# Kernel tuning notes

Measured on AMD Instinct MI355X. Metric: run time of the kernel, lower is better.

Reference implementation:

```python
import jax
import jax.numpy as jnp
from jax import lax
import numpy as np

D_MODEL = 1024
BATCH = 32
SEQ = 2048
DEPTH = 2

CTX_LEN = 256
GRID_W = 64
ROPE_THETA = 10000.0
RMS_EPS = 1e-6
QBLK = 128
NEG_INF = -1e30
N_BRANCH = 3

MLA_HEADS = 8
MLA_NOPE = 64
MLA_ROPE = 32
MLA_V = 64
MLA_Q_RANK = 384
MLA_KV_RANK = 256
MLA_WIDTH = MLA_HEADS * MLA_V
MLA_SCALE = (MLA_NOPE + MLA_ROPE) ** -0.5

SWA_HEADS = 8
SWA_KV_HEADS = 2
SWA_GROUP = SWA_HEADS // SWA_KV_HEADS
SWA_HEAD_DIM = 64
SWA_WIDTH = SWA_HEADS * SWA_HEAD_DIM
SWA_KV_WIDTH = SWA_KV_HEADS * SWA_HEAD_DIM
WINDOW = 128
SWA_BAND = QBLK + 2 * WINDOW
SWA_SCALE = SWA_HEAD_DIM ** -0.5

AX_HEADS = 8
AX_KV_HEADS = 2
AX_GROUP = AX_HEADS // AX_KV_HEADS
AX_HEAD_DIM = 64
AX_WIDTH = AX_HEADS * AX_HEAD_DIM
AX_KV_WIDTH = AX_KV_HEADS * AX_HEAD_DIM
AX_SCALE = AX_HEAD_DIM ** -0.5

KV_SPLITS = (MLA_KV_RANK, MLA_ROPE, SWA_KV_WIDTH, SWA_KV_WIDTH, AX_KV_WIDTH, AX_KV_WIDTH)
Q_SPLITS = (MLA_Q_RANK, SWA_WIDTH, AX_WIDTH, MLA_WIDTH, SWA_WIDTH, AX_WIDTH, N_BRANCH * D_MODEL)
KV_COLS = sum(KV_SPLITS)
IN_WIDTH = KV_COLS + sum(Q_SPLITS)


def _split(t, sizes):
    offs = np.cumsum(sizes)[:-1].tolist()
    return jnp.split(t, offs, axis=-1)


def rmsnorm(x, w):
    xf = x.astype(jnp.float32)
    y = xf * lax.rsqrt(jnp.mean(xf * xf, axis=-1, keepdims=True) + RMS_EPS)
    return (y * w.astype(jnp.float32)).astype(x.dtype)


def rope_1d(x, pos):
    d = x.shape[-1]
    T = x.shape[1]
    freqs = ROPE_THETA ** (-jnp.arange(0, d, 2, dtype=jnp.float32) / d)
    ang = pos.astype(jnp.float32)[:, None] * freqs[None, :]
    bshape = (T,) + (1,) * (x.ndim - 3) + (d // 2,)
    cos = jnp.cos(ang).reshape(bshape)
    sin = jnp.sin(ang).reshape(bshape)
    xf = x.astype(jnp.float32)
    x1, x2 = xf[..., : d // 2], xf[..., d // 2:]
    return jnp.concatenate([x1 * cos - x2 * sin, x1 * sin + x2 * cos], axis=-1).astype(x.dtype)


def rope_axial(x, pos_row, pos_col):
    h = x.shape[-1] // 2
    return jnp.concatenate([rope_1d(x[..., :h], pos_row), rope_1d(x[..., h:], pos_col)], axis=-1)


def _rope_fn(pos):
    if pos is None:
        return lambda t: t
    return lambda t: rope_axial(t, pos[0], pos[1])


def attend(q, k, v, scale, mask=None, sink=None):
    s = jnp.einsum('bqhgd,bkhd->bhgqk', q.astype(jnp.float32), k.astype(jnp.float32)) * scale
    if mask is not None:
        s = jnp.where(mask, s, NEG_INF)
    if sink is not None:
        sk = jnp.broadcast_to(sink.astype(jnp.float32)[None, :, :, None, None], s.shape[:-1] + (1,))
        p = jax.nn.softmax(jnp.concatenate([s, sk], axis=-1), axis=-1)[..., :-1]
    else:
        p = jax.nn.softmax(s, axis=-1)
    o = jnp.einsum('bhgqk,bkhd->bqhgd', p, v.astype(jnp.float32))
    return o.astype(v.dtype)


def dense_latent_attention(q, k, v, k_ctx, v_ctx, scale):
    B, T, Hkv, G, Dk = q.shape
    nb = T // QBLK
    kk = jnp.concatenate([k_ctx, k], axis=1)
    vv = jnp.concatenate([v_ctx, v], axis=1)
    qb = jnp.moveaxis(q.reshape(B, nb, QBLK, Hkv, G, Dk), 1, 0)
    ob = lax.map(lambda qi: attend(qi, kk, vv, scale), qb)
    return jnp.moveaxis(ob, 0, 1).reshape(B, T, Hkv, G, -1)


def window_latent_attention(q, k, v, k_ctx, v_ctx, sink, scale):
    B, T, Hkv, G, Dk = q.shape
    nb = T // QBLK
    Lc = k_ctx.shape[1]
    pad = ((0, 0), (WINDOW, WINDOW), (0, 0), (0, 0))
    kp = jnp.pad(k, pad)
    vp = jnp.pad(v, pad)
    qb = jnp.moveaxis(q.reshape(B, nb, QBLK, Hkv, G, Dk), 1, 0)
    k_off = jnp.arange(SWA_BAND, dtype=jnp.int32) - WINDOW
    rel = k_off[None, :] - jnp.arange(QBLK, dtype=jnp.int32)[:, None]
    local = jnp.abs(rel) <= WINDOW
    ctx_mask = jnp.ones((QBLK, Lc), dtype=bool)

    def block(args):
        i, qi = args
        start = i * QBLK
        kb = lax.dynamic_slice_in_dim(kp, start, SWA_BAND, axis=1)
        vb = lax.dynamic_slice_in_dim(vp, start, SWA_BAND, axis=1)
        k_abs = start + k_off
        valid = (k_abs >= 0) & (k_abs < T)
        mask = jnp.concatenate([ctx_mask, local & valid[None, :]], axis=1)
        kk = jnp.concatenate([k_ctx, kb], axis=1)
        vv = jnp.concatenate([v_ctx, vb], axis=1)
        return attend(qi, kk, vv, scale, mask=mask, sink=sink)

    ob = lax.map(block, (jnp.arange(nb, dtype=jnp.int32), qb))
    return jnp.moveaxis(ob, 0, 1).reshape(B, T, Hkv, G, -1)


def project_kv(p, lw, pos):
    B, T, _ = p.shape
    rope = _rope_fn(pos)
    ckv, kr, sk, sv, ak, av = _split(p, KV_SPLITS)
    kv_m = (rmsnorm(ckv, lw['mla_kv_norm']) @ lw['mla_w_ukv']).reshape(B, T, MLA_HEADS, MLA_NOPE + MLA_V)
    k_rope = rope(kr.reshape(B, T, 1, MLA_ROPE))
    k_m = jnp.concatenate([kv_m[..., :MLA_NOPE], jnp.broadcast_to(k_rope, (B, T, MLA_HEADS, MLA_ROPE))], axis=-1)
    v_m = kv_m[..., MLA_NOPE:]
    k_s = rope(sk.reshape(B, T, SWA_KV_HEADS, SWA_HEAD_DIM))
    v_s = sv.reshape(B, T, SWA_KV_HEADS, SWA_HEAD_DIM)
    k_a = rope(rmsnorm(ak.reshape(B, T, AX_KV_HEADS, AX_HEAD_DIM), lw['ax_k_norm']))
    v_a = av.reshape(B, T, AX_KV_HEADS, AX_HEAD_DIM)
    return k_m, v_m, k_s, v_s, k_a, v_a


def project_q(p, lw, pos):
    B, T, _ = p.shape
    rope = _rope_fn(pos)
    cq, sq, aq, z_m, z_s, z_a, g = _split(p, Q_SPLITS)
    q_m = (rmsnorm(cq, lw['mla_q_norm']) @ lw['mla_w_uq']).reshape(B, T, MLA_HEADS, 1, MLA_NOPE + MLA_ROPE)
    q_m = jnp.concatenate([q_m[..., :MLA_NOPE], rope(q_m[..., MLA_NOPE:])], axis=-1)
    q_s = rope(sq.reshape(B, T, SWA_KV_HEADS, SWA_GROUP, SWA_HEAD_DIM))
    q_a = rope(rmsnorm(aq.reshape(B, T, AX_KV_HEADS, AX_GROUP, AX_HEAD_DIM), lw['ax_q_norm']))
    return q_m, q_s, q_a, z_m, z_s, z_a, g


def merge_branches(o_m, o_s, o_a, z_m, z_s, z_a, g, lw):
    B, T = o_m.shape[:2]
    y_m = (o_m.reshape(B, T, MLA_WIDTH) * jax.nn.silu(z_m)) @ lw['w_o_mla']
    y_s = (o_s.reshape(B, T, SWA_WIDTH) * jax.nn.silu(z_s)) @ lw['w_o_swa']
    y_a = (o_a.reshape(B, T, AX_WIDTH) * jax.nn.silu(z_a)) @ lw['w_o_ax']
    g_m, g_s, g_a = jnp.split(g, N_BRANCH, axis=-1)
    y = jax.nn.sigmoid(g_m) * y_m + jax.nn.sigmoid(g_s) * y_s + jax.nn.sigmoid(g_a) * y_a
    return y @ lw['w_out']


def hybrid_layer(x, ctx, c, c_ctx, lw, pos, update_ctx):
    mod_x = jax.nn.silu(c) @ lw['ada_w'] + lw['ada_b']
    mod_c = jax.nn.silu(c_ctx) @ lw['ada_w'] + lw['ada_b']
    shift, scale, gate = jnp.split(mod_x[:, None, :], 3, axis=-1)
    c_shift, c_scale, c_gate = jnp.split(mod_c, 3, axis=-1)
    h = rmsnorm(x, lw['norm_w']) * (1 + scale) + shift
    hc = rmsnorm(ctx, lw['norm_w']) * (1 + c_scale) + c_shift

    p = h @ lw['w_in']
    k_m, v_m, k_s, v_s, k_a, v_a = project_kv(p[..., :KV_COLS], lw, pos)
    q_m, q_s, q_a, z_m, z_s, z_a, g = project_q(p[..., KV_COLS:], lw, pos)
    kc_m, vc_m, kc_s, vc_s, kc_a, vc_a = project_kv(hc @ lw['w_in'][:, :KV_COLS], lw, None)

    sink = lw['swa_sink'].reshape(SWA_KV_HEADS, SWA_GROUP)
    o_m = dense_latent_attention(q_m, k_m, v_m, kc_m, vc_m, MLA_SCALE)
    o_s = window_latent_attention(q_s, k_s, v_s, kc_s, vc_s, sink, SWA_SCALE)
    o_a = dense_latent_attention(q_a, k_a, v_a, kc_a, vc_a, AX_SCALE)
    x = x + gate * merge_branches(o_m, o_s, o_a, z_m, z_s, z_a, g, lw)

    if update_ctx:
        qc_m, qc_s, qc_a, zc_m, zc_s, zc_a, gc = project_q(hc @ lw['w_in'][:, KV_COLS:], lw, None)
        oc_m = attend(qc_m, kc_m, vc_m, MLA_SCALE)
        oc_s = attend(qc_s, kc_s, vc_s, SWA_SCALE, sink=sink)
        oc_a = attend(qc_a, kc_a, vc_a, AX_SCALE)
        ctx = ctx + c_gate * merge_branches(oc_m, oc_s, oc_a, zc_m, zc_s, zc_a, gc, lw)
    return x, ctx


def setup_inputs(seed: int = 0) -> dict:
    key = jax.random.key(seed)
    ks = jax.random.split(key, 20)
    D = D_MODEL
    f32 = jnp.float32

    def nrm(k, shape, scale):
        return jax.random.normal(k, shape, f32) * scale

    return {
        'x': nrm(ks[0], (BATCH, SEQ, D), 1.0),
        'c': nrm(ks[1], (BATCH, D), 1.0),
        'ctx': nrm(ks[2], (BATCH, CTX_LEN, D), 1.0),
        'c_ctx': nrm(ks[3], (D,), 1.0),
        'ada_w': nrm(ks[4], (DEPTH, D, 3 * D), 0.5 * D ** -0.5),
        'ada_b': nrm(ks[5], (DEPTH, 3 * D), 0.02),
        'norm_w': 1.0 + nrm(ks[6], (DEPTH, D), 0.1),
        'w_in': nrm(ks[7], (DEPTH, D, IN_WIDTH), D ** -0.5),
        'mla_q_norm': 1.0 + nrm(ks[8], (DEPTH, MLA_Q_RANK), 0.1),
        'mla_w_uq': nrm(ks[9], (DEPTH, MLA_Q_RANK, MLA_HEADS * (MLA_NOPE + MLA_ROPE)), MLA_Q_RANK ** -0.5),
        'mla_kv_norm': 1.0 + nrm(ks[10], (DEPTH, MLA_KV_RANK), 0.1),
        'mla_w_ukv': nrm(ks[11], (DEPTH, MLA_KV_RANK, MLA_HEADS * (MLA_NOPE + MLA_V)), MLA_KV_RANK ** -0.5),
        'swa_sink': nrm(ks[12], (DEPTH, SWA_HEADS), 0.5),
# ... rest of the reference not shown
```

## Files before the change

kernel.hip:

```cpp
#include <hip/hip_runtime.h>
#include <hip/hip_cooperative_groups.h>
#include <cstdio>
#include <cstdint>
namespace cg = cooperative_groups;

#ifndef MULTI_LAUNCH
#define MULTI_LAUNCH 0
#endif

#define LAS __attribute__((address_space(3)))
typedef unsigned short bf16_t;
typedef short bf16x8 __attribute__((ext_vector_type(8)));
typedef float f32x4 __attribute__((ext_vector_type(4)));
typedef unsigned u32x2 __attribute__((ext_vector_type(2)));
typedef unsigned u32x4 __attribute__((ext_vector_type(4)));

constexpr int DM = 1024, NBATCH = 32, SEQ = 2048, CTXL = 256, SROWS = CTXL + SEQ;
constexpr int NB = 16, NCHUNK = NBATCH / NB, R = NB * SROWS;
constexpr int INW = 6816, N1 = 27 * 256;
constexpr float EPS = 1e-6f;
constexpr float LOG2E = 1.4426950408889634f;
constexpr float QS64 = 0.125f * LOG2E;
constexpr float QS96 = 0.10206207261596575f * LOG2E;
constexpr int NPHASE = 1 + NCHUNK * 13;
// ... 223 lines not shown
            f32x4 w4[2][2];
#pragma unroll
            for (int bj = 0; bj < 2; ++bj)
#pragma unroll
                for (int n = 0; n < 2; ++n) w4[bj][n] = nrm ? *(const f32x4*)(nw + bj * 32 + n * 16 + 4 * fq) : (f32x4){1.f, 1.f, 1.f, 1.f};
#pragma unroll
            for (int ai = 0; ai < 2; ++ai)
#pragma unroll
                for (int m = 0; m < 4; ++m) {
                    const int rl = ai * 128 + wr * 64 + m * 16 + fr; const size_t row = (size_t)(row0 + rl);
                    f32x4 v[2][2];
#pragma unroll
                    for (int bj = 0; bj < 2; ++bj) { v[bj][0] = acc[ai][bj][m][0]; v[bj][1] = acc[ai][bj][m][1]; }
                    if (nrm) {
                        const float s = xsum4((sq4(v[0][0]) + sq4(v[0][1])) + (sq4(v[1][0]) + sq4(v[1][1])));
                        const float rn = __builtin_amdgcn_rsqf(s * (1.0f / 64.0f) + EPS);
#pragma unroll
                        for (int bj = 0; bj < 2; ++bj)
#pragma unroll
                            for (int n = 0; n < 2; ++n) v[bj][n] = v[bj][n] * rn * w4[bj][n];
                    }
                    if (!isctx) {
                        const int t = rr0 + rl - CTXL;
                        rot4(v[0][0], v[0][1], (float)(t >> 6), 4 * fq, FEXP16);
                        rot4(v[1][0], v[1][1], (float)(t & 63), 4 * fq, FEXP16);
                    }
#pragma unroll
                    for (int bj = 0; bj < 2; ++bj)
#pragma unroll
                        for (int n = 0; n < 2; ++n) st4(dst + row * ld + hcol + bj * 32 + n * 16 + 4 * fq, v[bj][n] * qs);
                    asm volatile("" ::: "memory");
                }
        } else if (ct == 4) {
#pragma unroll
            for (int ai = 0; ai < 2; ++ai) {
                bf16_t* vt = c.bp(ai ? OFF_VAT : OFF_VST) + ((size_t)(bl * 2 + wr) * 64) * SROWS + rr0;
#pragma unroll
                for (int m = 0; m < 4; ++m) {
                    const int d = m * 16 + fr;
#pragma unroll
                    for (int bj = 0; bj < 2; ++bj)
#pragma unroll
                        for (int n = 0; n < 2; ++n) st4(vt + (size_t)d * SROWS + bj * 128 + wc * 32 + n * 16 + 4 * fq, acc[ai][bj][m][n]);
                }
            }
        } else {
            const bool isz = ct < 15; bf16_t* dst = c.bp(isz ? OFF_Z : OFF_G); const int ld = isz ? 1536 : 3072; const int cb = (isz ? (ct - 9) : (ct - 15)) * 256;
            const float zsel = isz ? 1.0f : 0.f, gsel = isz ? 0.f : 1.0f;
#pragma unroll
            for (int ai = 0; ai < 2; ++ai)
#pragma unroll
                for (int m = 0; m < 4; ++m) {
                    const size_t row = (size_t)(row0 + ai * 128 + wr * 64 + m * 16 + fr);
#pragma unroll
                    for (int bj = 0; bj < 2; ++bj) {
                        f32x4 v0 = acc[ai][bj][m][0], v1 = acc[ai][bj][m][1];
#pragma unroll
                        for (int j = 0; j < 4; ++j) { v0[j] = __builtin_amdgcn_rcpf(1.0f + ex2(v0[j])) * (zsel * v0[j] + gsel); v1[j] = __builtin_amdgcn_rcpf(1.0f + ex2(v1[j])) * (zsel * v1[j] + gsel); }
                        st8(dst + row * ld + cb + bj * 128 + wc * 32 + 8 * fq, v0, v1);
                    }
                    asm volatile("" ::: "memory");
                }
        }
    }
};

struct SchedP3 {
    Cx c; int which, total, nrt;
    __device__ __forceinline__ SchedP3(const Cx& c_, int w) : c(c_), which(w) { nrt = (w == 1) ? 144 : (c_.l == 0 ? 144 : 128); total = nrt * (w ? 4 : 3); }
    __device__ __forceinline__ bool next(int i, Unit& u) const {
        const int L = i * c.G + c.vcu; if (L >= total) return false;
        const int nct = which ? 4 : 3; const int ri = L / nct, ct = L - ri * nct;
        int rt, isctx = 0;
        if (ri < 128) rt = (ri >> 3) * 9 + 1 + (ri & 7); else { rt = (ri - 128) * 9; isctx = 1; }
        if (which == 0) {
            u.a = (const char*)(c.ws() + OFF_CQ) + (size_t)rt * 256 * 384 * 2;
            u.b = (const char*)(c.ws() + OFF_W2A) + ((size_t)c.l * 768 + (size_t)ct * 256) * 384 * 2;
        } else {
            const char* arow = (const char*)(c.ws() + OFF_CKV) + (size_t)rt * 256 * 256 * 2;
            const char* wrow = (const char*)(c.ws() + OFF_W2B) + ((size_t)c.l * 1024 + (size_t)ct * 256) * 256 * 2;
            if (ct >= 2) { u.a = wrow; u.b = arow; } else { u.a = arow; u.b = wrow; }
        }
        u.p0 = rt * 256; u.p1 = ct; u.p2 = isctx; u.p3 = 0; return true;
    }
};
struct EpiP3 {
    Cx c; int which;
    __device__ __forceinline__ bool keep(const Unit&) const { return false; }
    __device__ __forceinline__ void operator()(AccRef acc, const Unit& u, int wr, int wc, int fr, int fq) const {
        const int row0 = u.p0, ct = u.p1; const bool isctx = u.p2 != 0;
        const int bl = row0 / SROWS, rr0 = row0 - bl * SROWS;
        const float* ss = c.fp(OFF_SS);
        if (which == 0) {
            bf16_t* qm = c.bp(OFF_QM);
#pragma unroll
            for (int ai = 0; ai < 2; ++ai) {
              float rsv[4];
#pragma unroll
              for (int m = 0; m < 4; ++m) {
                    const size_t row = (size_t)(row0 + ai * 128 + wr * 64 + m * 16 + fr);
                    const f32x4 s0 = *(const f32x4*)(ss + row * 20 + 8), s1 = *(const f32x4*)(ss + row * 20 + 12), s2 = *(const f32x4*)(ss + row * 20 + 16);
                    const float sum = ((s0[0] + s0[1]) + (s0[2] + s0[3])) + ((s1[0] + s1[1]) + (s1[2] + s1[3])) + ((s2[0] + s2[1]) + (s2[2] + s2[3]));
                    rsv[m] = __builtin_amdgcn_rsqf(sum * (1.0f / 384.0f) + EPS) * QS96;
              }
              asm volatile("" ::: "memory");
#pragma unroll
                for (int m = 0; m < 4; ++m) {
                    const int rl = ai * 128 + wr * 64 + m * 16 + fr; const size_t row = (size_t)(row0 + rl);
                    const float rs = rsv[m];
#pragma unroll
                    for (int bj = 0; bj < 2; ++bj) {
                        f32x4 v0 = acc[ai][bj][m][0] * rs, v1 = acc[ai][bj][m][1] * rs;
                        if (ct < 2) {
                            const int head = ct * 4 + bj * 2 + (wc >> 1), d = (wc & 1) * 32 + 4 * fq;
                            st4(qm + row * 768 + head * 96 + d, v0); st4(qm + row * 768 + head * 96 + d + 16, v1);
                        } else {
                            const int head = bj * 4 + wc;
                            if (!isctx) { const int t = rr0 + rl - CTXL; const float pos = (fq >> 1) ? (float)(t & 63) : (float)(t >> 6); rot4(v0, v1, pos, (4 * fq) & 7, FEXP8); }
                            st4(qm + row * 768 + head * 96 + 64 + 4 * fq, v0); st4(qm + row * 768 + head * 96 + 80 + 4 * fq, v1);
                        }
                    }
                }
              asm volatile("" ::: "memory");
            }
        } else if (ct < 2) {
            bf16_t* km = c.bp(OFF_KM);
#pragma unroll
            for (int ai = 0; ai < 2; ++ai) {
              float rsv[4];
#pragma unroll
              for (int m = 0; m < 4; ++m) {
                    const size_t row = (size_t)(row0 + ai * 128 + wr * 64 + m * 16 + fr);
                    const f32x4 s0 = *(const f32x4*)(ss + row * 20), s1 = *(const f32x4*)(ss + row * 20 + 4);
                    const float sum = ((s0[0] + s0[1]) + (s0[2] + s0[3])) + ((s1[0] + s1[1]) + (s1[2] + s1[3]));
                    rsv[m] = __builtin_amdgcn_rsqf(sum * (1.0f / 256.0f) + EPS);
              }
              asm volatile("" ::: "memory");
#pragma unroll
                for (int m = 0; m < 4; ++m) {
                    const int rl = ai * 128 + wr * 64 + m * 16 + fr; const size_t row = (size_t)(row0 + rl);
                    const float rs = rsv[m];
#pragma unroll
                    for (int bj = 0; bj < 2; ++bj) {
                        const int head = ct * 4 + bj * 2 + (wc >> 1), d = (wc & 1) * 32 + 4 * fq;
                        st4(km + row * 768 + head * 96 + d, acc[ai][bj][m][0] * rs); st4(km + row * 768 + head * 96 + d + 16, acc[ai][bj][m][1] * rs);
                    }
                }
              asm volatile("" ::: "memory");
            }
        } else {
#pragma unroll
            for (int bj = 0; bj < 2; ++bj)
#pragma unroll
                for (int n = 0; n < 2; ++n) {
                    const int tl = bj * 128 + wc * 32 + n * 16 + 4 * fq;
                    f32x4 rs;
#pragma unroll
                    for (int j = 0; j < 4; ++j) {
                        const size_t row = (size_t)(row0 + tl + j);
                        const f32x4 s0 = *(const f32x4*)(ss + row * 20), s1 = *(const f32x4*)(ss + row * 20 + 4);
                        const float sum = ((s0[0] + s0[1]) + (s0[2] + s0[3])) + ((s1[0] + s1[1]) + (s1[2] + s1[3]));
                        rs[j] = __builtin_amdgcn_rsqf(sum * (1.0f / 256.0f) + EPS);
                    }
#pragma unroll
                    for (int ai = 0; ai < 2; ++ai) {
                        bf16_t* vt = c.bp(OFF_VMT) + ((size_t)(bl * 8 + (ct - 2) * 4 + ai * 2 + wr) * 64) * SROWS + rr0 + tl;
#pragma unroll
                        for (int m = 0; m < 4; ++m) st4(vt + (size_t)(m * 16 + fr) * SROWS, acc[ai][bj][m][n] * rs);
                    }
                    asm volatile("" ::: "memory");
                }
        }
    }
};

struct SchedP5 {
    Cx c; int ntile;
    __device__ __forceinline__ SchedP5(const Cx& c_) : c(c_) { ntile = (c_.l == 0 ? 144 : 128) * 4; }
    __device__ __forceinline__ bool next(int i, Unit& u) const {
        const int it = i / 3, br = i - it * 3;
        const int L = it * c.G + c.vcu; if (L >= ntile) return false;
        const int ri = L >> 2, ct = L & 3; int rt;
        if (ri < 128) rt = (ri >> 3) * 9 + 1 + (ri & 7); else rt = (ri - 128) * 9;
        u.a = (const char*)(c.ws() + OFF_Z) + ((size_t)rt * 256 * 1536 + (size_t)br * 512) * 2;
        u.b = (const char*)(c.ws() + OFF_W3) + (((size_t)c.l * 3 + br) * 1024 + (size_t)ct * 256) * 512 * 2;
        u.p0 = rt * 256; u.p1 = ct; u.p2 = br; u.p3 = 0; return true;
    }
};
typedef f32x4 (&AccRefM)[2][2][4][2];
struct EpiP5 {
    Cx c;
    __device__ __forceinline__ bool keep(const Unit& u) const { return u.p2 < 2; }
    __device__ __forceinline__ void operator()(AccRefM acc, const Unit& u, int wr, int wc, int fr, int fq) const {
        const int row0 = u.p0, ct = u.p1, br = u.p2;
        bf16_t* y = c.bp(OFF_H); const bf16_t* g = c.bp(OFF_G);
#pragma unroll
        for (int ai = 0; ai < 2; ++ai) {
            u32x4 gw[4][2], hw[4][2];
#pragma unroll
            for (int m = 0; m < 4; ++m)
#pragma unroll
                for (int bj = 0; bj < 2; ++bj) {
                    const size_t row = (size_t)(row0 + ai * 128 + wr * 64 + m * 16 + fr); const int col = ct * 256 + bj * 128 + wc * 32 + 8 * fq;
                    gw[m][bj] = *(const u32x4*)(g + row * 3072 + br * 1024 + col);
                    if (br < 2) hw[m][bj] = *(const u32x4*)(g + row * 3072 + (br + 1) * 1024 + col);
                }
#pragma unroll
            for (int m = 0; m < 4; ++m)
#pragma unroll
                for (int bj = 0; bj < 2; ++bj) {
                    const u32x4 w = gw[m][bj];
                    f32x4 s0 = (f32x4){bflo(w.x), bfhi(w.x), bflo(w.y), bfhi(w.y)}, s1 = (f32x4){bflo(w.z), bfhi(w.z), bflo(w.w), bfhi(w.w)};
                    if (br < 2) {
                        const u32x4 v = hw[m][bj];
                        const f32x4 d0 = (f32x4){bflo(v.x), bfhi(v.x), bflo(v.y), bfhi(v.y)}, d1 = (f32x4){bflo(v.z), bfhi(v.z), bflo(v.w), bfhi(v.w)};
#pragma unroll
                        for (int j = 0; j < 4; ++j) { s0[j] *= __builtin_amdgcn_rcpf(fmaxf(d0[j], 1e-20f)); s1[j] *= __builtin_amdgcn_rcpf(fmaxf(d1[j], 1e-20f)); }
                        acc[ai][bj][m][0] = acc[ai][bj][m][0] * s0; acc[ai][bj][m][1] = acc[ai][bj][m][1] * s1;
                    } else {
                        const size_t row = (size_t)(row0 + ai * 128 + wr * 64 + m * 16 + fr); const int col = ct * 256 + bj * 128 + wc * 32 + 8 * fq;
                        st8(y + row * 1024 + col, acc[ai][bj][m][0] * s0, acc[ai][bj][m][1] * s1);
                    }
                }
            asm volatile("" ::: "memory");
        }
    }
};

struct SchedP6 {
    Cx c; int ntile;
    __device__ __forceinline__ SchedP6(const Cx& c_) : c(c_) { ntile = (c_.l == 0 ? 144 : 128) * 4; }
    __device__ __forceinline__ bool next(int i, Unit& u) const {
        const int L = i * c.G + c.vcu; if (L >= ntile) return false;
        const int ri = L >> 2, ct = L & 3; int rt, isctx = 0, grow;
        if (ri < 128) { rt = (ri >> 3) * 9 + 1 + (ri & 7); grow = (c.ch * NB + (ri >> 3)) * SEQ + (ri & 7) * 256; }
        else { rt = (ri - 128) * 9; isctx = 1; grow = (c.ch * NB + (ri - 128)) * CTXL; }
        u.a = (const char*)(c.ws() + OFF_H) + (size_t)rt * 256 * 1024 * 2;
        u.b = (const char*)(c.ws() + OFF_W4) + ((size_t)c.l * 1024 + (size_t)ct * 256) * 1024 * 2;
        u.p0 = rt * 256; u.p1 = ct; u.p2 = isctx; u.p3 = grow; return true;
    }
};
struct EpiP6 {
    Cx c;
    __device__ __forceinline__ bool keep(const Unit&) const { return false; }
    __device__ __forceinline__ void operator()(AccRef acc, const Unit& u, int wr, int wc, int fr, int fq) const {
        const int ct = u.p1; const bool isctx = u.p2 != 0; const int grow = u.p3;
        const float* src; float* dst; const float* gate;
        if (isctx) { src = c.p->ctx; dst = c.fp(OFF_CTX1); gate = c.fp(OFF_MODX) + ((size_t)c.l * 33 + 32) * 3072 + 2048; }
        else { src = (c.l == 0) ? c.p->x : c.p->out; dst = c.p->out; gate = c.fp(OFF_MODX) + ((size_t)c.l * 33 + (grow >> 11)) * 3072 + 2048; }
#pragma unroll
        for (int bj = 0; bj < 2; ++bj) {
            const int col = ct * 256 + bj * 128 + wc * 32 + 8 * fq;
            const f32x4 gt0 = *(const f32x4*)(gate + col), gt1 = *(const f32x4*)(gate + col + 4);
#pragma unroll
            for (int ai = 0; ai < 2; ++ai) {
                f32x4 xo[4][2];
#pragma unroll
                for (int m = 0; m < 4; ++m) {
                    const size_t row = (size_t)(grow + ai * 128 + wr * 64 + m * 16 + fr);
                    xo[m][0] = *(const f32x4*)(src + row * 1024 + col); xo[m][1] = *(const f32x4*)(src + row * 1024 + col + 4);
                }
#pragma unroll
                for (int m = 0; m < 4; ++m) {
                    const size_t row = (size_t)(grow + ai * 128 + wr * 64 + m * 16 + fr);
                    *(f32x4*)(dst + row * 1024 + col) = xo[m][0] + gt0 * acc[ai][bj][m][0];
                    *(f32x4*)(dst + row * 1024 + col + 4) = xo[m][1] + gt1 * acc[ai][bj][m][1];
                }
                asm volatile("" ::: "memory");
            }
        }
    }
};

constexpr int A_PV = 144, A_KB = 13312, A_STG = A_KB + 64 * A_PV;
template <int DK>
__device__ __forceinline__ void attn_unit(LAS unsigned char* lds, const bf16_t* __restrict__ Qp, int ldq, const bf16_t* __restrict__ Kp, int ldk,
                                          const bf16_t* __restrict__ VTp, bf16_t* Zp, int q0, int nq, int kb0, int kb1, bool swa, float m_init, float l_init_, const int tid, const bool grp = false, const float* sinkp = nullptr) {
    constexpr int KS = DK / 32, PK = DK * 2 + 16, KCH = DK / 8;
    const int wave = __builtin_amdgcn_readfirstlane(tid >> 6), lane = tid & 63, fr = lane & 15, fq = lane >> 4;
    const bool active = grp ? true : (wave * 64 < nq);
    const int qw = q0 + (grp ? (wave & 1) * 64 : wave * 64);
    if (grp) { Qp += (wave >> 1) * 64; Zp += (wave >> 1) * 64; }
    const float l_init = grp ? ex2(sinkp[wave >> 1] * LOG2E) : l_init_;
    constexpr int KSR = (DK == 96) ? 2 : KS;
    constexpr int QL_OFF = 2 * A_STG, QL_PITCH = 80;
    bf16x8 qf[4][KSR];
#pragma unroll
    for (int n = 0; n < 4; ++n)
#pragma unroll
        for (int ks = 0; ks < KSR; ++ks) qf[n][ks] = active ? *(const bf16x8*)(Qp + (size_t)(qw + n * 16 + fr) * ldq + ks * 32 + fq * 8) : (bf16x8){0, 0, 0, 0, 0, 0, 0, 0};
    LAS unsigned char* qlds = lds + QL_OFF + wave * (64 * QL_PITCH);
    if (DK == 96) {
#pragma unroll
        for (int n = 0; n < 4; ++n) {
            const bf16x8 t = active ? *(const bf16x8*)(Qp + (size_t)(qw + n * 16 + fr) * ldq + 64 + fq * 8) : (bf16x8){0, 0, 0, 0, 0, 0, 0, 0};
            *(LAS bf16x8*)(qlds + (n * 16 + fr) * QL_PITCH + fq * 16) = t;
        }
    }
    f32x4 O[4][4];
#pragma unroll
    for (int a = 0; a < 4; ++a)
#pragma unroll
        for (int b = 0; b < 4; ++b) O[a][b] = (f32x4){0.f, 0.f, 0.f, 0.f};
    constexpr bool LMF = true;
    float mrun[4], lrun[4]; f32x4 L5[4]; f32x4 negm[4];
    const bf16x8 ones = (bf16x8){0x3F80, 0x3F80, 0x3F80, 0x3F80, 0x3F80, 0x3F80, 0x3F80, 0x3F80};
#pragma unroll
    for (int n = 0; n < 4; ++n) { negm[n] = (f32x4){0.f, 0.f, 0.f, 0.f}; mrun[n] = 0.f; lrun[n] = (fq == 0) ? l_init : 0.f; L5[n] = (f32x4){l_init, l_init, l_init, l_init}; }
    const int nT = 4 + (kb1 - kb0);
    const int kr0 = tid / KCH, kc0 = tid - kr0 * KCH;
    const int t2 = tid + 512; const int kr1 = t2 / KCH, kc1 = t2 - kr1 * KCH;
    const bool k2 = (DK == 96) && (tid < 256);
    const int vr = tid >> 3, vc = tid & 7;
    bf16x8 kreg0, kreg1 = (bf16x8){0, 0, 0, 0, 0, 0, 0, 0}, vreg;
#define A_LOAD(i) do { const int _r0 = (((i) < 4) ? (i) : kb0 + ((i) - 4)) * 64; \
        kreg0 = *(const bf16x8*)(Kp + (size_t)(_r0 + kr0) * ldk + kc0 * 8); \
        if (k2) kreg1 = *(const bf16x8*)(Kp + (size_t)(_r0 + kr1) * ldk + kc1 * 8); \
        vreg = *(const bf16x8*)(VTp + (size_t)vr * SROWS + _r0 + vc * 8); } while (0)
#define A_STORE(buf) do { LAS unsigned char* _b = lds + (buf) * A_STG; \
        *(LAS bf16x8*)(_b + kr0 * PK + kc0 * 16) = kreg0; \
        if (k2) *(LAS bf16x8*)(_b + kr1 * PK + kc1 * 16) = kreg1; \
        *(LAS bf16x8*)(_b + A_KB + vr * A_PV + vc * 16) = vreg; } while (0)
    A_LOAD(0); A_STORE(0);
    __syncthreads();
    for (int i = 0; i < nT; ++i) {
        if (i + 1 < nT) A_LOAD(i + 1);
        const int kt = (i < 4) ? i : kb0 + (i - 4);
        const bool lat = i >= 4;
        const int kl = (kt - 4) * 64, tqw = qw - CTXL;
        bool doit = active;
        if (swa && lat) { if (kl + 63 < tqw - 128 || kl > tqw + 191) doit = false; }
        if (doit) {
            const LAS unsigned char* kbuf = lds + (i & 1) * A_STG; const LAS unsigned char* vbuf = kbuf + A_KB;
#pragma unroll 1
            for (int half = 0; half < 2; ++half) {
                f32x4 S[2][4];
#pragma unroll
                for (int m = 0; m < 2; ++m)
#pragma unroll
                    for (int n = 0; n < 4; ++n) { S[m][n] = negm[n]; }
                const LAS unsigned char* kb = kbuf + (half * 32 + fr) * PK + fq * 16;
#pragma unroll
                for (int ks = 0; ks < KS; ++ks) {
                    const bf16x8 k0 = *(const LAS bf16x8*)(kb + ks * 64);
                    const bf16x8 k1 = *(const LAS bf16x8*)(kb + 16 * PK + ks * 64);
#pragma unroll
                    for (int n = 0; n < 4; ++n) {
                        bf16x8 qv;
                        if (ks < KSR) qv = qf[n][ks < KSR ? ks : 0]; else qv = *(const LAS bf16x8*)(qlds + (n * 16 + fr) * QL_PITCH + fq * 16);
                        S[0][n] = __builtin_amdgcn_mfma_f32_16x16x32_bf16(k0, qv, S[0][n], 0, 0, 0);
                        S[1][n] = __builtin_amdgcn_mfma_f32_16x16x32_bf16(k1, qv, S[1][n], 0, 0, 0);
                    }
                }
                if (swa && lat) {
#pragma unroll
                    for (int m = 0; m < 2; ++m)
#pragma unroll
                        for (int n = 0; n < 4; ++n)
#pragma unroll
                            for (int j = 0; j < 4; ++j) {
                                const int df = (tqw + n * 16 + fr) - (kl + half * 32 + m * 16 + 4 * fq + j);
                                if (df > 128 || df < -128) S[m][n][j] = -1e30f;
                            }
                }
                constexpr bool PREFV = (DK == 64);
                bf16x8 vfp[2];
                if (PREFV) {
#pragma unroll
                    for (int dt = 0; dt < 2; ++dt) {
                        const LAS unsigned char* vp = vbuf + (dt * 16 + fr) * A_PV + (half * 32 + 4 * fq) * 2;
                        const u32x2 lo = *(const LAS u32x2*)vp, hi = *(const LAS u32x2*)(vp + 32);
                        vfp[dt] = __builtin_bit_cast(bf16x8, (u32x4){lo.x, lo.y, hi.x, hi.y});
                    }
                    __builtin_amdgcn_sched_barrier(0);
                }
                asm volatile("s_nop 7\n\ts_nop 3" : "+v"(S[0][0]), "+v"(S[0][1]), "+v"(S[0][2]), "+v"(S[0][3]), "+v"(S[1][0]), "+v"(S[1][1]), "+v"(S[1][2]), "+v"(S[1][3]));
                float lm[4];
#pragma unroll
                for (int n = 0; n < 4; ++n) {
                    if (true) lm[n] = vmax2(vmax3(S[0][n][0], S[0][n][1], S[0][n][2]), vmax3(S[0][n][3], S[1][n][0], vmax3(S[1][n][1], S[1][n][2], S[1][n][3])));
                    else lm[n] = fmaxf(fmaxf(fmaxf(S[0][n][0], S[0][n][1]), fmaxf(S[0][n][2], S[0][n][3])), fmaxf(fmaxf(S[1][n][0], S[1][n][1]), fmaxf(S[1][n][2], S[1][n][3])));
                }
                const bool first = (i == 0) && (half == 0);
                if (first || __builtin_amdgcn_ballot_w64((true ? vmax2(vmax3(lm[0], lm[1], lm[2]), lm[3]) : fmaxf(fmaxf(lm[0], lm[1]), fmaxf(lm[2], lm[3]))) > 8.0f) != 0ull) {
#pragma unroll
                    for (int n = 0; n < 4; ++n) {
                        float mx = lm[n]; mx = fmaxf(mx, __shfl_xor(mx, 16)); mx = fmaxf(mx, __shfl_xor(mx, 32));
                        const float d = first ? mx : fmaxf(mx, 0.f), alpha = ex2(-d);
                        mrun[n] += d; negm[n] = negm[n] - d; if (LMF) L5[n] = L5[n] * alpha; else lrun[n] *= alpha;
#pragma unroll
                        for (int dt = 0; dt < 4; ++dt) O[dt][n] = O[dt][n] * alpha;
                        S[0][n] = S[0][n] - d; S[1][n] = S[1][n] - d;
                    }
                }
                bf16x8 pf[4];
#pragma unroll
                for (int n = 0; n < 4; ++n) {
                    f32x4 p0, p1;
#pragma unroll
                    for (int j = 0; j < 4; ++j) { p0[j] = ex2(S[0][n][j]); p1[j] = ex2(S[1][n][j]); }
                    if (!LMF) lrun[n] += (((p0[0] + p0[1]) + (p0[2] + p0[3])) + ((p1[0] + p1[1]) + (p1[2] + p1[3])));
                    u32x4 w; w.x = pk(p0[0], p0[1]); w.y = pk(p0[2], p0[3]); w.z = pk(p1[0], p1[1]); w.w = pk(p1[2], p1[3]);
                    pf[n] = __builtin_bit_cast(bf16x8, w);
                }
#pragma unroll
                for (int n = 0; n < 4; ++n) if (LMF) L5[n] = __builtin_amdgcn_mfma_f32_16x16x32_bf16(ones, pf[n], L5[n], 0, 0, 0);
#pragma unroll
                for (int dt = 0; dt < 4; ++dt) {
                    const LAS unsigned char* vp = vbuf + (dt * 16 + fr) * A_PV + (half * 32 + 4 * fq) * 2;
                    bf16x8 vf;
                    if (PREFV && dt < 2) vf = vfp[dt];
                    else { const u32x2 lo = *(const LAS u32x2*)vp, hi = *(const LAS u32x2*)(vp + 32); vf = __builtin_bit_cast(bf16x8, (u32x4){lo.x, lo.y, hi.x, hi.y}); }
#pragma unroll
                    for (int n = 0; n < 4; ++n) O[dt][n] = __builtin_amdgcn_mfma_f32_16x16x32_bf16(vf, pf[n], O[dt][n], 0, 0, 0);
                }
            }
        }
        if (i + 1 < nT) A_STORE((i + 1) & 1);
        __syncthreads();
    }
#undef A_LOAD
#undef A_STORE
    if (active) {
        u32x2 zw[4][4];
#pragma unroll
        for (int n = 0; n < 4; ++n)
#pragma unroll
            for (int dt = 0; dt < 4; ++dt) zw[n][dt] = *(const u32x2*)(Zp + (size_t)(qw + n * 16 + fr) * 1536 + 4 * fq + dt * 16);
        asm volatile("" ::: "memory");
#pragma unroll
        for (int n = 0; n < 4; ++n) {
            const float inv = __builtin_amdgcn_rcpf(LMF ? L5[n][0] : xsum4(lrun[n]));
            bf16_t* zr = Zp + (size_t)(qw + n * 16 + fr) * 1536 + 4 * fq;
#pragma unroll
            for (int dt = 0; dt < 4; ++dt) { const u32x2 w = zw[n][dt]; const f32x4 z = (f32x4){bflo(w.x), bfhi(w.x), bflo(w.y), bfhi(w.y)}; st4(zr + dt * 16, O[dt][n] * inv * z); }
        }
    }
}

__device__ __forceinline__ void attn_phase(LAS unsigned char* lds, const Cx& c) {
    const int nlat = NB * 8 * 4;
    const int total = 3 * nlat + (c.l == 0 ? NB * 24 : 0);
    for (int i = 0;; ++i) {
        const int L = i * c.G + c.vcu; if (L >= total) break;
        int type, bl, head, q0, nq, kb0, kb1;
        if (L < 3 * nlat) { type = L / nlat; const int r = L - type * nlat; bl = r >> 5; head = (r >> 2) & 7; const int qb = r & 3; q0 = CTXL + qb * 512; nq = 512; kb0 = 4; kb1 = 36;
            if (type == 2) {
                const int kvh = (r >> 4) & 1, qb16 = r & 15; head = kvh * 4; q0 = CTXL + qb16 * 128; nq = 128;
                const int t0 = qb16 * 2; kb0 = 4 + (t0 - 2 < 0 ? 0 : t0 - 2); kb1 = 4 + (t0 + 4 > 32 ? 32 : t0 + 4); } }
        else { const int r = L - 3 * nlat; bl = r / 24; const int hh = r - bl * 24; type = hh >> 3; head = hh & 7; q0 = 0; nq = 256; kb0 = 4; kb1 = 4; }
        const size_t rb = (size_t)bl * SROWS;
        if (type == 0) {
            attn_unit<96>(lds, c.bp(OFF_QM) + rb * 768 + head * 96, 768, c.bp(OFF_KM) + rb * 768 + head * 96, 768,
                          c.bp(OFF_VMT) + ((size_t)(bl * 8 + head) * 64) * SROWS, c.bp(OFF_Z) + rb * 1536 + head * 64, q0, nq, kb0, kb1, false, -1e30f, 0.f, c.tid);
        } else if (type == 1) {
            attn_unit<64>(lds, c.bp(OFF_QA) + rb * 512 + head * 64, 512, c.bp(OFF_KA) + rb * 128 + (head >> 2) * 64, 128,
                          c.bp(OFF_VAT) + ((size_t)(bl * 2 + (head >> 2)) * 64) * SROWS, c.bp(OFF_Z) + rb * 1536 + 1024 + head * 64, q0, nq, kb0, kb1, false, -1e30f, 0.f, c.tid);
        } else {
            const float sk = c.p->swa_sink[c.l * 8 + head] * LOG2E;
            attn_unit<64>(lds, c.bp(OFF_QS) + rb * 512 + head * 64, 512, c.bp(OFF_KS) + rb * 128 + (head >> 2) * 64, 128,
                          c.bp(OFF_VST) + ((size_t)(bl * 2 + (head >> 2)) * 64) * SROWS, c.bp(OFF_Z) + rb * 1536 + 512 + head * 64, q0, nq, kb0, kb1, nq == 128, 0.f, ex2(sk), c.tid, nq == 128, c.p->swa_sink + c.l * 8 + head);
        }
    }
}

__device__ __forceinline__ int orig32(int s) { const int half = s >> 4, t = s & 15; return (t >> 3) * 16 + half * 8 + (t & 7); }
__device__ __forceinline__ int colmap1(int n) {
    const int t = n >> 8, r = n & 255;
    switch (t) {
    case 0: return permrow(r);
    case 1: return 800 + permrow(r);
    case 2: return r < 128 ? 1056 + permrow(r) : (r < 160 ? 256 + orig32(r - 128) : -1);
    case 3: { const int bj = r >> 7, wc = (r >> 5) & 3, d = bj * 32 + (r & 31); return (wc < 2 ? 288 + wc * 64 : 544 + (wc - 2) * 64) + d; }
    case 4: return r < 128 ? 416 + r : 672 + (r - 128);
    case 5: case 6: case 7: case 8: { const int bj = r >> 7, wc = (r >> 5) & 3, d = bj * 32 + (r & 31); const int head = ((t - 5) & 1) * 4 + wc; return (t < 7 ? 1184 : 1696) + head * 64 + d; }
    default: return t < 15 ? 2208 + (t - 9) * 256 + permrow(r) : 3744 + (t - 15) * 256 + permrow(r);
    }
}
__device__ __forceinline__ int colmap2a(int n) { if (n < 512) return (n >> 6) * 96 + (n & 63); const int r = n - 512; return (r >> 5) * 96 + 64 + orig32(r & 31); }
__device__ __forceinline__ int colmap2b(int n) { if (n < 512) return (n >> 6) * 128 + (n & 63); const int r = n - 512; return (r >> 6) * 128 + 64 + (r & 63); }

__device__ __forceinline__ void prep_phase(LAS unsigned char* lds, const Cx& c) {
    const KParams p_ = c.p; const int tid = c.tid;
    LAS float* lf = (LAS float*)lds;
    for (int u = c.bid; u < 288; u += c.G) {
        const int l = u / 144, rem = u - l * 144, cg64 = rem / 3, sg = rem - cg64 * 3;
        __syncthreads();
        for (int idx = tid; idx < 11 * 1024; idx += 512) { const int r = idx >> 10, k = idx & 1023, gr = sg * 11 + r; const float v = gr < 32 ? p_->c[gr * 1024 + k] : p_->c_ctx[k]; lf[idx] = v * sigm(v); }
        __syncthreads();
        const int col = tid & 63, ks = tid >> 6;
        float a[11];
#pragma unroll
        for (int r = 0; r < 11; ++r) a[r] = 0.f;
        const float* w = p_->ada_w + ((size_t)l * 1024 + ks * 128) * 3072 + cg64 * 64 + col;
        for (int k = 0; k < 128; ++k) { const float wv = w[(size_t)k * 3072];
#pragma unroll
            for (int r = 0; r < 11; ++r) a[r] += lf[r * 1024 + ks * 128 + k] * wv; }
#pragma unroll
        for (int r = 0; r < 11; ++r) lf[11264 + (ks * 11 + r) * 64 + col] = a[r];
        __syncthreads();
        for (int idx = tid; idx < 704; idx += 512) { const int r = idx >> 6, cc = idx & 63; float s = p_->ada_b[l * 3072 + cg64 * 64 + cc];
#pragma unroll
            for (int q = 0; q < 8; ++q) s += lf[11264 + (q * 11 + r) * 64 + cc];
            c.fp(OFF_MODX)[((size_t)l * 33 + sg * 11 + r) * 3072 + cg64 * 64 + cc] = s; }
    }
    for (int u = c.bid; u < 2 * 2504; u += c.G) {
        const int l = u / 2504; int r = u - l * 2504;
        const float* src; const float* ksc = nullptr; bf16_t* dst; int K, Ns, job; float wsc = 1.0f;
        if (r < 1728) { job = 0; src = p_->w_in + (size_t)l * 1024 * INW; Ns = INW; K = 1024; dst = c.bp(OFF_W1) + (size_t)l * N1 * 1024; }
        else if ((r -= 1728) < 72) { job = 1; src = p_->mla_w_uq + (size_t)l * 384 * 768; Ns = 768; K = 384; dst = c.bp(OFF_W2A) + (size_t)l * 768 * 384; ksc = p_->mla_q_norm + l * 384; }
        else if ((r -= 72) < 64) { job = 2; src = p_->mla_w_ukv + (size_t)l * 256 * 1024; Ns = 1024; K = 256; dst = c.bp(OFF_W2B) + (size_t)l * 1024 * 256; ksc = p_->mla_kv_norm + l * 256; }
        else if ((r -= 64) < 384) { job = 3; const int br = r >> 7; r &= 127; src = (br == 0 ? p_->w_o_mla : br == 1 ? p_->w_o_swa : p_->w_o_ax) + (size_t)l * 512 * 1024; Ns = 1024; K = 512; dst = c.bp(OFF_W3) + ((size_t)l * 3 + br) * 1024 * 512; wsc = -0.6931471805599453f; }
        else { r -= 384; job = 3; src = p_->w_out + (size_t)l * 1024 * 1024; Ns = 1024; K = 1024; dst = c.bp(OFF_W4) + (size_t)l * 1024 * 1024; }
        const int nkt = K >> 6, n0 = (r / nkt) * 64, k0 = (r % nkt) * 64;
        if (job == 0 && n0 >= 9 * 256) wsc = -LOG2E;
        __syncthreads();
        { const int nl = tid & 63; const int n = n0 + nl; const int sc = job == 0 ? colmap1(n) : job == 1 ? colmap2a(n) : job == 2 ? colmap2b(n) : permrow(n);
#pragma unroll
          for (int i = 0; i < 8; ++i) { const int kl = (tid >> 6) + 8 * i; float v = sc >= 0 ? src[(size_t)(k0 + kl) * Ns + sc] : 0.f; if (ksc) v *= ksc[k0 + kl]; lf[nl * 65 + kl] = v * wsc; } }
        __syncthreads();
        { const int nl = tid >> 3, kc = tid & 7; const LAS float* t = lf + nl * 65 + kc * 8;
          u32x4 w; w.x = pk(t[0], t[1]); w.y = pk(t[2], t[3]); w.z = pk(t[4], t[5]); w.w = pk(t[6], t[7]);
          *(u32x4*)(dst + (size_t)(n0 + nl) * K + k0 + kc * 8) = w; }
    }
}

__device__ __forceinline__ float wave_sum(float v) { v += __shfl_xor(v, 32); v += __shfl_xor(v, 16); v += __shfl_xor(v, 8); v += __shfl_xor(v, 4); v += __shfl_xor(v, 2); v += __shfl_xor(v, 1); return v; }
__device__ __forceinline__ void modnorm_phase(const Cx& c) {
    const KParams p_ = c.p; const int wave = c.tid >> 6, lane = c.tid & 63;
    const float* nw = p_->norm_w + c.l * 1024;
    for (int row = c.bid * 8 + wave; row < R; row += c.G * 8) {
        const int bl = row / SROWS, rr = row - bl * SROWS, sample = c.ch * NB + bl;
        const float* src; const float* mod;
        if (rr < CTXL) { src = (c.l == 0 ? p_->ctx : c.fp(OFF_CTX1)) + ((size_t)sample * CTXL + rr) * 1024; mod = c.fp(OFF_MODX) + ((size_t)c.l * 33 + 32) * 3072; }
        else { src = (c.l == 0 ? p_->x : p_->out) + ((size_t)sample * SEQ + rr - CTXL) * 1024; mod = c.fp(OFF_MODX) + ((size_t)c.l * 33 + sample) * 3072; }
        f32x4 v[4], w4[4], sc[4], sh[4]; float s = 0.f;
#pragma unroll
        for (int i = 0; i < 4; ++i) { const int col = i * 256 + lane * 4; v[i] = *(const f32x4*)(src + col); w4[i] = *(const f32x4*)(nw + col); sc[i] = *(const f32x4*)(mod + 1024 + col); sh[i] = *(const f32x4*)(mod + col); }
#pragma unroll
        for (int i = 0; i < 4; ++i) s += sq4(v[i]);
        s = wave_sum(s); const float rs = __builtin_amdgcn_rsqf(s * (1.0f / 1024.0f) + EPS);
        bf16_t* h = c.bp(OFF_H) + (size_t)row * 1024;
#pragma unroll
        for (int i = 0; i < 4; ++i) st4(h + i * 256 + lane * 4, v[i] * rs * w4[i] * (sc[i] + 1.0f) + sh[i]);
    }
}
__device__ __forceinline__ void finalnorm_phase(const Cx& c) {
    const KParams p_ = c.p; const int wave = c.tid >> 6, lane = c.tid & 63;
    f32x4 fw[4];
#pragma unroll
    for (int i = 0; i < 4; ++i) fw[i] = *(const f32x4*)(p_->final_norm_w + i * 256 + lane * 4);
    for (int r = c.bid * 8 + wave; r < NB * SEQ; r += c.G * 8) {
        float* xr = p_->out + ((size_t)c.ch * NB * SEQ + r) * 1024;
        f32x4 v[4]; float s = 0.f;
#pragma unroll
        for (int i = 0; i < 4; ++i) { v[i] = *(const f32x4*)(xr + i * 256 + lane * 4); s += sq4(v[i]); }
        s = wave_sum(s); const float rs = __builtin_amdgcn_rsqf(s * (1.0f / 1024.0f) + EPS);
#pragma unroll
        for (int i = 0; i < 4; ++i) { const int col = i * 256 + lane * 4; *(f32x4*)(xr + col) = v[i] * rs * fw[i]; }
    }
}


#define XB_TMO      128
#define XB_XCNT(j)  (256  + 64 * (j))
#define XB_XSUB(j)  (1280 + 64 * (j))
#define XB_XGEN(j)  (2304 + 64 * (j))
#define XB_TOP      3328
#define XB_TOPGEN   3392
#define XCD_BAR_WORDS 3456
#define XB_SPIN_CAP (1u << 20)
__device__ __forceinline__ unsigned xb_ld(unsigned* p)              { return __hip_atomic_load(p, __ATOMIC_RELAXED, __HIP_MEMORY_SCOPE_AGENT); }
__device__ __forceinline__ unsigned xb_add(unsigned* p, unsigned v) { return __hip_atomic_fetch_add(p, v, __ATOMIC_RELAXED, __HIP_MEMORY_SCOPE_AGENT); }
__device__ __forceinline__ unsigned xb_xcc_id() { return (unsigned)__builtin_amdgcn_s_getreg((3 << 11) | 20) & 0xFu; }
#define XB_SPIN(cond, bar) do { unsigned _sp = 0; while (cond) { __builtin_amdgcn_s_sleep(1); \
    if ((++_sp & 255u) == 0u) { if (xb_ld(&(bar)[XB_TMO])) break; if (_sp > XB_SPIN_CAP) { atomicAdd(&(bar)[XB_TMO], 1u); break; } } } } while (0)
struct XcdBarrier { unsigned* bar; unsigned x; volatile LAS unsigned* st; };
__device__ __forceinline__ XcdBarrier xcd_barrier_post(unsigned* bar, volatile LAS unsigned* st) {
    XcdBarrier b; b.bar = bar; b.x = xb_xcc_id(); b.st = st;
    if (threadIdx.x == 0) (void)xb_add(&bar[XB_XCNT(b.x)], 1u);
    return b;
}
__device__ __forceinline__ void xcd_barrier_complete(unsigned* bar, unsigned x, unsigned& nloc, unsigned& nx) {
    const unsigned G = gridDim.x * gridDim.y * gridDim.z;
    unsigned sum, cnt, mine, sp = 0u;
    for (;;) {
        sum = 0u; cnt = 0u; mine = 0u;
#pragma unroll
        for (unsigned j = 0; j < 16; ++j) { const unsigned c = xb_ld(&bar[XB_XCNT(j)]); sum += c; cnt += (c > 0u) ? 1u : 0u; mine = (j == x) ? c : mine; }
        if (sum == G) break;
        __builtin_amdgcn_s_sleep(1);
        if ((++sp & 255u) == 0u) { if (xb_ld(&bar[XB_TMO])) break; if (sp > XB_SPIN_CAP) { atomicAdd(&bar[XB_TMO], 1u); break; } }
    }
    nloc = mine > 0u ? mine : 1u; nx = cnt > 0u ? cnt : 1u;
}
__device__ __forceinline__ void xcd_barrier(const XcdBarrier& b) {
    asm volatile("s_waitcnt vmcnt(0)" ::: "memory");
    __syncthreads();
    if (threadIdx.x == 0) {
        unsigned* bar = b.bar;
        __builtin_amdgcn_s_waitcnt(0);
        unsigned nloc = b.st[0], nx = b.st[1];
        if (nloc == 0u) { xcd_barrier_complete(bar, b.x, nloc, nx); b.st[0] = nloc; b.st[1] = nx; }
        const unsigned old = xb_add(&bar[XB_XSUB(b.x)], 1u);
        const unsigned gen = old / nloc;
        if (old + 1u == (gen + 1u) * nloc) {
            __builtin_amdgcn_fence(__ATOMIC_RELEASE, "agent");
            asm volatile("s_waitcnt vmcnt(0)" ::: "memory");
            const unsigned og = xb_add(&bar[XB_TOP], 1u);
            const unsigned tg = og / nx;
            if (og + 1u == (tg + 1u) * nx) xb_add(&bar[XB_TOPGEN], 1u);
            else XB_SPIN(xb_ld(&bar[XB_TOPGEN]) == tg, bar);
            __builtin_amdgcn_fence(__ATOMIC_ACQUIRE, "agent");
            xb_add(&bar[XB_XGEN(b.x)], 1u);
            asm volatile("s_waitcnt vmcnt(0)" ::: "memory");
        } else {
            XB_SPIN(xb_ld(&bar[XB_XGEN(b.x)]) == gen, bar);
            __builtin_amdgcn_fence(__ATOMIC_ACQUIRE, "agent");
            asm volatile("s_waitcnt vmcnt(0)" ::: "memory");
        }
    }
    __syncthreads();
}

extern __shared__ __attribute__((aligned(16))) unsigned char smem_raw[];

__global__ void __launch_bounds__(512) fwd_megakernel(Params p) {
    LAS unsigned char* lds = (LAS unsigned char*)smem_raw;
    Cx c; c.G = gridDim.x; c.ch = 0; c.l = 0;
    const int ph_lo = p.ph_lo, ph_hi = p.ph_hi;
    volatile LAS unsigned* bst = (volatile LAS unsigned*)(lds + pg8::STAGE_BYTES);
    unsigned* bar = (unsigned*)(p.ws + OFF_BAR);
    if (threadIdx.x < 2) bst[threadIdx.x] = 0u;
    if (ph_hi - ph_lo > 1 && blockIdx.x == 0) for (int i = threadIdx.x; i < XCD_BAR_WORDS; i += 512) bar[i] = 0u;
    for (int ph = ph_lo; ph < ph_hi; ++ph) {
        {
            KParams kp = (KParams)__builtin_amdgcn_kernarg_segment_ptr(); asm volatile("" : "+s"(kp)); c.p = kp;
            int t_ = threadIdx.x; asm volatile("" : "+v"(t_)); c.tid = t_;
            int b_ = blockIdx.x; asm volatile("" : "+s"(b_)); c.bid = b_; c.vcu = vcu_of(b_, c.G);
        }
        if (ph == 0) prep_phase(lds, c);
        else {
            const int q = ph - 1; c.ch = q / 13; const int s = q - c.ch * 13; c.l = s / 6; const int k = (s == 12) ? 6 : s - c.l * 6; if (s == 12) c.l = 1;
            if (k == 0) modnorm_phase(c);
            else if (k == 1) { const pg8::Gemm g{1024, 1024, 1024}; pg8::gemm_phase(lds, g, SchedP2(c), EpiP2{c}, c.tid); }
            else if (k == 2) { { const pg8::Gemm g{384, 384, 384}; pg8::gemm_phase(lds, g, SchedP3(c, 0), EpiP3{c, 0}, c.tid); }
                               { const pg8::Gemm g{256, 256, 256}; pg8::gemm_phase(lds, g, SchedP3(c, 1), EpiP3{c, 1}, c.tid); } }
            else if (k == 3) attn_phase(lds, c);
            else if (k == 4) { const pg8::Gemm g{1536, 512, 512}; pg8::gemm_phase(lds, g, SchedP5(c), EpiP5{c}, c.tid); }
            else if (k == 5) { const pg8::Gemm g{1024, 1024, 1024}; pg8::gemm_phase(lds, g, SchedP6(c), EpiP6{c}, c.tid); }
            else finalnorm_phase(c);
        }
        if (ph + 1 < ph_hi) {
            unsigned* barp = (unsigned*)(c.p->ws + OFF_BAR);
            if (ph == ph_lo) { cg::this_grid().sync(); (void)xcd_barrier_post(barp, bst); }
            else { XcdBarrier xb; xb.bar = barp; xb.x = xb_xcc_id(); xb.st = bst; xcd_barrier(xb); }
        }
    }
}

constexpr int LDS_BYTES = pg8::STAGE_BYTES + 256;

extern "C" void kernel_launch(void* const* d_in, const int* in_sizes, int n_in, void* d_out, int out_size, void* d_ws, size_t ws_size, hipStream_t stream) {
    static int grid = 0;
    if (grid == 0) {
        if (n_in != 20 || ws_size < WS_END) { fprintf(stderr, "kernel_launch: unexpected inputs (n_in %d, ws %zu < %zu)\n", n_in, ws_size, (size_t)WS_END); grid = -1; return; }
        int dev = 0, cus = 0, per_cu = 0;
        (void)hipGetDevice(&dev); (void)hipDeviceGetAttribute(&cus, hipDeviceAttributeMultiprocessorCount, dev);
        if (hipFuncSetAttribute((const void*)fwd_megakernel, hipFuncAttributeMaxDynamicSharedMemorySize, LDS_BYTES) != hipSuccess) { fprintf(stderr, "kernel_launch: hipFuncSetAttribute failed\n"); grid = -1; return; }
        if (hipOccupancyMaxActiveBlocksPerMultiprocessor(&per_cu, (const void*)fwd_megakernel, 512, LDS_BYTES) != hipSuccess || per_cu < 1) { fprintf(stderr, "kernel_launch: occupancy query says %d\n", per_cu); per_cu = 1; }
        (void)hipGetLastError();
        grid = cus * 1;
        if (grid <= 0) grid = 256;
    }
    if (grid < 0) return;
    Params p{};
    const float** dst = (const float**)&p;
    for (int i = 0; i < 20; ++i) dst[i] = (const float*)d_in[i];
    p.out = (float*)d_out; p.ws = (unsigned char*)d_ws;
#if MULTI_LAUNCH
    for (int ph = 0; ph < NPHASE; ++ph) { p.ph_lo = ph; p.ph_hi = ph + 1; hipLaunchKernelGGL(fwd_megakernel, dim3(grid), dim3(512), LDS_BYTES, stream, p); }
#else
    p.ph_lo = 0; p.ph_hi = NPHASE;
    void* args[] = {&p};
    hipError_t e = hipLaunchCooperativeKernel((const void*)fwd_megakernel, dim3(grid), dim3(512), args, LDS_BYTES, stream);
    if (e != hipSuccess) fprintf(stderr, "cooperative launch failed: %s (grid %d)\n", hipGetErrorString(e), grid);
#endif
}
```

Before: 6.354 ms.

## Prefetch next weight tile during prep conversion; restrict LMF path to 64-dim heads

The weight-conversion loop in the prep phase is restructured as a software pipeline. Each iteration issues the global loads for the next tile before writing the current tile's packed bf16 output, so load latency overlaps with the LDS transpose and store. Separately, the LMF attention variant is limited to head dim 64, so the DK=96 (MLA) path now uses the other softmax bookkeeping. The cost is extra registers for the prefetched values and tile descriptors.

```diff
diff --git a/kernel.hip b/kernel.hip
--- a/kernel.hip
+++ b/kernel.hip
@@ -549,7 +549,7 @@
     for (int a = 0; a < 4; ++a)
 #pragma unroll
         for (int b = 0; b < 4; ++b) O[a][b] = (f32x4){0.f, 0.f, 0.f, 0.f};
-    constexpr bool LMF = true;
+    constexpr bool LMF = (DK == 64);
     float mrun[4], lrun[4]; f32x4 L5[4]; f32x4 negm[4];
     const bf16x8 ones = (bf16x8){0x3F80, 0x3F80, 0x3F80, 0x3F80, 0x3F80, 0x3F80, 0x3F80, 0x3F80};
 #pragma unroll
@@ -727,7 +727,26 @@
 __device__ __forceinline__ int colmap2a(int n) { if (n < 512) return (n >> 6) * 96 + (n & 63); const int r = n - 512; return (r >> 5) * 96 + 64 + orig32(r & 31); }
 __device__ __forceinline__ int colmap2b(int n) { if (n < 512) return (n >> 6) * 128 + (n & 63); const int r = n - 512; return (r >> 6) * 128 + 64 + (r & 63); }
 
+struct WTile { const float* src; const float* ksc; bf16_t* dst; int K, Ns, job, n0, k0; float wsc; };
+__device__ __forceinline__ void wtile_decode(const Cx& c, int u, WTile& t) {
+    const KParams p_ = c.p;
+    const int l = u / 2504; int r = u - l * 2504;
+    t.ksc = nullptr; t.wsc = 1.0f;
+    if (r < 1728) { t.job = 0; t.src = p_->w_in + (size_t)l * 1024 * INW; t.Ns = INW; t.K = 1024; t.dst = c.bp(OFF_W1) + (size_t)l * N1 * 1024; }
+    else if ((r -= 1728) < 72) { t.job = 1; t.src = p_->mla_w_uq + (size_t)l * 384 * 768; t.Ns = 768; t.K = 384; t.dst = c.bp(OFF_W2A) + (size_t)l * 768 * 384; t.ksc = p_->mla_q_norm + l * 384; }
+    else if ((r -= 72) < 64) { t.job = 2; t.src = p_->mla_w_ukv + (size_t)l * 256 * 1024; t.Ns = 1024; t.K = 256; t.dst = c.bp(OFF_W2B) + (size_t)l * 1024 * 256; t.ksc = p_->mla_kv_norm + l * 256; }
+    else if ((r -= 64) < 384) { t.job = 3; const int br = r >> 7; r &= 127; t.src = (br == 0 ? p_->w_o_mla : br == 1 ? p_->w_o_swa : p_->w_o_ax) + (size_t)l * 512 * 1024; t.Ns = 1024; t.K = 512; t.dst = c.bp(OFF_W3) + ((size_t)l * 3 + br) * 1024 * 512; t.wsc = -0.6931471805599453f; }
+    else { r -= 384; t.job = 3; t.src = p_->w_out + (size_t)l * 1024 * 1024; t.Ns = 1024; t.K = 1024; t.dst = c.bp(OFF_W4) + (size_t)l * 1024 * 1024; }
+    const int nkt = t.K >> 6; t.n0 = (r / nkt) * 64; t.k0 = (r % nkt) * 64;
+    if (t.job == 0 && t.n0 >= 9 * 256) t.wsc = -LOG2E;
+}
+__device__ __forceinline__ void wtile_load(const WTile& t, int tid, float (&vals)[8]) {
+    const int nl = tid & 63; const int n = t.n0 + nl; const int sc = t.job == 0 ? colmap1(n) : t.job == 1 ? colmap2a(n) : t.job == 2 ? colmap2b(n) : permrow(n);
+#pragma unroll
+    for (int i = 0; i < 8; ++i) { const int kl = (tid >> 6) + 8 * i; float v = sc >= 0 ? t.src[(size_t)(t.k0 + kl) * t.Ns + sc] : 0.f; if (t.ksc) v *= t.ksc[t.k0 + kl]; vals[i] = v * t.wsc; }
+}
 __device__ __forceinline__ void prep_phase(LAS unsigned char* lds, const Cx& c) {
+    const bool mode_w = true;
     const KParams p_ = c.p; const int tid = c.tid;
     LAS float* lf = (LAS float*)lds;
     for (int u = c.bid; u < 288; u += c.G) {
@@ -751,24 +770,27 @@
             for (int q = 0; q < 8; ++q) s += lf[11264 + (q * 11 + r) * 64 + cc];
             c.fp(OFF_MODX)[((size_t)l * 33 + sg * 11 + r) * 3072 + cg64 * 64 + cc] = s; }
     }
-    for (int u = c.bid; u < 2 * 2504; u += c.G) {
-        const int l = u / 2504; int r = u - l * 2504;
-        const float* src; const float* ksc = nullptr; bf16_t* dst; int K, Ns, job; float wsc = 1.0f;
-        if (r < 1728) { job = 0; src = p_->w_in + (size_t)l * 1024 * INW; Ns = INW; K = 1024; dst = c.bp(OFF_W1) + (size_t)l * N1 * 1024; }
-        else if ((r -= 1728) < 72) { job = 1; src = p_->mla_w_uq + (size_t)l * 384 * 768; Ns = 768; K = 384; dst = c.bp(OFF_W2A) + (size_t)l * 768 * 384; ksc = p_->mla_q_norm + l * 384; }
-        else if ((r -= 72) < 64) { job = 2; src = p_->mla_w_ukv + (size_t)l * 256 * 1024; Ns = 1024; K = 256; dst = c.bp(OFF_W2B) + (size_t)l * 1024 * 256; ksc = p_->mla_kv_norm + l * 256; }
-        else if ((r -= 64) < 384) { job = 3; const int br = r >> 7; r &= 127; src = (br == 0 ? p_->w_o_mla : br == 1 ? p_->w_o_swa : p_->w_o_ax) + (size_t)l * 512 * 1024; Ns = 1024; K = 512; dst = c.bp(OFF_W3) + ((size_t)l * 3 + br) * 1024 * 512; wsc = -0.6931471805599453f; }
-        else { r -= 384; job = 3; src = p_->w_out + (size_t)l * 1024 * 1024; Ns = 1024; K = 1024; dst = c.bp(OFF_W4) + (size_t)l * 1024 * 1024; }
-        const int nkt = K >> 6, n0 = (r / nkt) * 64, k0 = (r % nkt) * 64;
-        if (job == 0 && n0 >= 9 * 256) wsc = -LOG2E;
-        __syncthreads();
-        { const int nl = tid & 63; const int n = n0 + nl; const int sc = job == 0 ? colmap1(n) : job == 1 ? colmap2a(n) : job == 2 ? colmap2b(n) : permrow(n);
-#pragma unroll
-          for (int i = 0; i < 8; ++i) { const int kl = (tid >> 6) + 8 * i; float v = sc >= 0 ? src[(size_t)(k0 + kl) * Ns + sc] : 0.f; if (ksc) v *= ksc[k0 + kl]; lf[nl * 65 + kl] = v * wsc; } }
-        __syncthreads();
-        { const int nl = tid >> 3, kc = tid & 7; const LAS float* t = lf + nl * 65 + kc * 8;
-          u32x4 w; w.x = pk(t[0], t[1]); w.y = pk(t[2], t[3]); w.z = pk(t[4], t[5]); w.w = pk(t[6], t[7]);
-          *(u32x4*)(dst + (size_t)(n0 + nl) * K + k0 + kc * 8) = w; }
+    if (mode_w) {
+        WTile cur, nxt; float vals[8], nvals[8];
+        int u = c.bid;
+        bool have = u < 2 * 2504;
+        if (have) { wtile_decode(c, u, cur); wtile_load(cur, tid, vals); }
+        while (have) {
+            __syncthreads();
+            { const int nl = tid & 63;
+#pragma unroll
+              for (int i = 0; i < 8; ++i) lf[nl * 65 + (tid >> 6) + 8 * i] = vals[i]; }
+            __syncthreads();
+            const int un = u + c.G; const bool hn = un < 2 * 2504;
+            if (hn) { wtile_decode(c, un, nxt); wtile_load(nxt, tid, nvals); }
+            { const int nl = tid >> 3, kc = tid & 7; const LAS float* t = lf + nl * 65 + kc * 8;
+              u32x4 w; w.x = pk(t[0], t[1]); w.y = pk(t[2], t[3]); w.z = pk(t[4], t[5]); w.w = pk(t[6], t[7]);
+              *(u32x4*)(cur.dst + (size_t)(cur.n0 + nl) * cur.K + cur.k0 + kc * 8) = w; }
+            if (hn) { cur = nxt;
+#pragma unroll
+                for (int i = 0; i < 8; ++i) vals[i] = nvals[i]; }
+            u = un; have = hn;
+        }
     }
 }
 
```

After: 6.332 ms. No clear change (-0.4%).
